# Optimization experiments

Hardware: AMD Instinct MI355X
Metric: run time of the kernel (lower is better)

The kernel has to match this reference:

```python
"""One layer of a hybrid decoder trunk with parallel head groups (Hymba-style).

x: (BATCH, SEQ, D_MODEL) float32 -> returns (BATCH, SEQ, D_MODEL).
Layer:
  h   = RMSNorm_pre(x)
  [q_a|k_a|v_a|q_b|k_b|v_b] = h @ W_in          (one combined projection)
  y_a = sliding-window GQA with learned sinks + ALiBi (8 q heads, 2 kv heads, window 128)
  y_b = differential attention + ALiBi (4 heads, dual 64-d q/k, 128-d v, learned lambda)
  x   = x + RMSNorm_post(concat(y_a, y_b) @ W_out)
  x   = x + RMSNorm_post(W_down(gelu(g) * v)), [g|v] = causal_dwconv3(RMSNorm_pre(x) @ W_up)
"""
import math
import jax, jax.numpy as jnp
from jax import lax
import numpy as np

D_MODEL = 1024
BATCH = 4
SEQ = 8192
DEPTH = 1

HEAD_DIM = 64
SWA_Q_HEADS = 8
SWA_KV_HEADS = 2
SWA_GROUP = SWA_Q_HEADS // SWA_KV_HEADS
WINDOW = 128
DIFF_HEADS = 4
DIFF_V_DIM = 2 * HEAD_DIM
SWA_WIDTH = SWA_Q_HEADS * HEAD_DIM
DIFF_WIDTH = DIFF_HEADS * DIFF_V_DIM
MIX_WIDTH = SWA_WIDTH + DIFF_WIDTH
QA_COLS = SWA_Q_HEADS * HEAD_DIM
KA_COLS = SWA_KV_HEADS * HEAD_DIM
VA_COLS = SWA_KV_HEADS * HEAD_DIM
QB_COLS = DIFF_HEADS * 2 * HEAD_DIM
KB_COLS = DIFF_HEADS * 2 * HEAD_DIM
VB_COLS = DIFF_HEADS * DIFF_V_DIM
IN_COLS = QA_COLS + KA_COLS + VA_COLS + QB_COLS + KB_COLS + VB_COLS
IN_SPLITS = (QA_COLS, QA_COLS + KA_COLS, QA_COLS + KA_COLS + VA_COLS,
             QA_COLS + KA_COLS + VA_COLS + QB_COLS,
             QA_COLS + KA_COLS + VA_COLS + QB_COLS + KB_COLS)
Q_BLOCK = 128
D_FF = 4 * D_MODEL
CONV_WIDTH = 3
EPS = 1e-6


def rms_norm(x, g):
    xf = x.astype(jnp.float32)
    xf = xf * lax.rsqrt(jnp.mean(xf * xf, axis=-1, keepdims=True) + EPS)
    return (xf * g.astype(jnp.float32)).astype(x.dtype)


def alibi_slopes(n):
    """Standard ALiBi geometric slopes for n heads, sorted steepest first."""
    def pow2(m):
        start = 2.0 ** (-8.0 / m)
        return [start ** (i + 1) for i in range(m)]
    if math.log2(n).is_integer():
        s = pow2(n)
    else:
        c = 2 ** int(math.floor(math.log2(n)))
        s = pow2(c) + pow2(2 * c)[0::2][: n - c]
    return np.array(sorted(s, reverse=True), dtype=np.float32)


def swa_sink_attention(q, k, v, sinks, slopes):
    """q: (B,S,Hq,dh); k,v: (B,S,Hkv,dh); sinks, slopes: (Hq,). Returns (B,S,Hq*dh)."""
    B, S = q.shape[0], q.shape[1]
    nb = S // WINDOW
    qb = q.reshape(B, nb, WINDOW, SWA_KV_HEADS, SWA_GROUP, HEAD_DIM)
    kb = k.reshape(B, nb, WINDOW, SWA_KV_HEADS, HEAD_DIM)
    vb = v.reshape(B, nb, WINDOW, SWA_KV_HEADS, HEAD_DIM)
    pad = ((0, 0), (1, 0), (0, 0), (0, 0), (0, 0))
    kk = jnp.concatenate([jnp.pad(kb, pad)[:, :-1], kb], axis=2)
    vv = jnp.concatenate([jnp.pad(vb, pad)[:, :-1], vb], axis=2)
    scores = jnp.einsum("bnqhgd,bnkhd->bnhgqk", qb, kk).astype(jnp.float32)
    scores = scores * (HEAD_DIM ** -0.5)
    qpos = jnp.arange(WINDOW)[:, None] + WINDOW
    kpos = jnp.arange(2 * WINDOW)[None, :]
    dist = qpos - kpos
    valid = (dist >= 0) & (dist < WINDOW)
    abs_k = jnp.arange(nb)[:, None, None] * WINDOW + kpos[None] - WINDOW
    valid = valid[None] & (abs_k >= 0)
    sl = slopes.reshape(SWA_KV_HEADS, SWA_GROUP)[:, :, None, None]
    scores = scores - sl * dist.astype(jnp.float32)[None, None]
    scores = jnp.where(valid[None, :, None, None], scores, -jnp.inf)
    sink = jnp.broadcast_to(
        sinks.astype(jnp.float32).reshape(1, 1, SWA_KV_HEADS, SWA_GROUP, 1, 1),
        scores.shape[:-1] + (1,))
    p = jax.nn.softmax(jnp.concatenate([scores, sink], axis=-1), axis=-1)[..., :-1]
    out = jnp.einsum("bnhgqk,bnkhd->bnqhgd", p.astype(v.dtype), vv)
    return out.reshape(B, S, SWA_Q_HEADS * HEAD_DIM)


def diff_attention(q, k, v, lam, slopes, subln_g, lambda_init):
    """q,k: (B,S,H,2,dh); v: (B,S,H,2dh); lam scalar; slopes (H,). Returns (B,S,H*2dh)."""
    B, S = q.shape[0], q.shape[1]
    nb = S // Q_BLOCK
    qb = q.reshape(B, nb, Q_BLOCK, DIFF_HEADS, 2, HEAD_DIM).transpose(1, 0, 2, 3, 4, 5)
    kpos = jnp.arange(S)

    def block(args):
        q_blk, i = args
        s = jnp.einsum("bqhmd,bkhmd->bhmqk", q_blk, k).astype(jnp.float32)
        s = s * (HEAD_DIM ** -0.5)
        dist = (i * Q_BLOCK + jnp.arange(Q_BLOCK))[:, None] - kpos[None, :]
        s = s - slopes[None, :, None, None, None] * dist.astype(jnp.float32)
        s = jnp.where(dist >= 0, s, -jnp.inf)
        p = jax.nn.softmax(s, axis=-1)
        p_diff = p[:, :, 0] - lam * p[:, :, 1]
        return jnp.einsum("bhqk,bkhe->bqhe", p_diff.astype(v.dtype), v)

    out = lax.map(block, (qb, jnp.arange(nb)))
    out = out.transpose(1, 0, 2, 3, 4).reshape(B, S, DIFF_HEADS, DIFF_V_DIM)
    out = rms_norm(out, subln_g) * (1.0 - lambda_init)
    return out.reshape(B, S, DIFF_HEADS * DIFF_V_DIM)


def conv_ffn(h, w_up, conv_w, conv_b, w_down):
    u = jnp.einsum("bsd,df->bsf", h, w_up)
    up = jnp.pad(u, ((0, 0), (CONV_WIDTH - 1, 0), (0, 0)))
    S = u.shape[1]
    c = (conv_w[0] * up[:, 0:S] + conv_w[1] * up[:, 1:S + 1]
         + conv_w[2] * up[:, 2:S + 2] + conv_b)
    g, val = jnp.split(c, 2, axis=-1)
    return jnp.einsum("bsf,fd->bsd", jax.nn.gelu(g, approximate=True) * val, w_down)


def setup_inputs(seed: int = 0) -> dict:
    key = jax.random.key(seed)
    ks = jax.random.split(key, 18)
    f32 = jnp.float32

    def nrm(k, shape, scale):
        return jax.random.normal(k, shape, f32) * scale

    def gain(k, shape):
        return 1.0 + 0.05 * jax.random.normal(k, shape, f32)

    return {
        "x": nrm(ks[0], (BATCH, SEQ, D_MODEL), 1.0),
        "attn_pre_g": gain(ks[1], (DEPTH, D_MODEL)),
        "w_in": nrm(ks[2], (DEPTH, D_MODEL, IN_COLS), D_MODEL ** -0.5),
        "swa_sinks": nrm(ks[3], (DEPTH, SWA_Q_HEADS), 0.5),
        "swa_out_g": gain(ks[4], (DEPTH, SWA_WIDTH)),
        "diff_lq1": nrm(ks[5], (DEPTH, HEAD_DIM), 0.1),
        "diff_lk1": nrm(ks[6], (DEPTH, HEAD_DIM), 0.1),
        "diff_lq2": nrm(ks[7], (DEPTH, HEAD_DIM), 0.1),
        "diff_lk2": nrm(ks[8], (DEPTH, HEAD_DIM), 0.1),
        "diff_subln_g": gain(ks[9], (DEPTH, DIFF_V_DIM)),
        "w_out": nrm(ks[10], (DEPTH, MIX_WIDTH, D_MODEL), MIX_WIDTH ** -0.5),
        "attn_post_g": gain(ks[11], (DEPTH, D_MODEL)),
        "ffn_pre_g": gain(ks[12], (DEPTH, D_MODEL)),
        "w_up": nrm(ks[13], (DEPTH, D_MODEL, 2 * D_FF), D_MODEL ** -0.5),
        "conv_w": nrm(ks[14], (DEPTH, CONV_WIDTH, 2 * D_FF), CONV_WIDTH ** -0.5),
        "conv_b": nrm(ks[15], (DEPTH, 2 * D_FF), 0.02),
        "w_down": nrm(ks[16], (DEPTH, D_FF, D_MODEL), D_FF ** -0.5),
        "ffn_post_g": gain(ks[17], (DEPTH, D_MODEL)),
    }


def reference(x, attn_pre_g, w_in, swa_sinks, swa_out_g, diff_lq1, diff_lk1, diff_lq2,
              diff_lk2, diff_subln_g, w_out, attn_post_g, ffn_pre_g, w_up, conv_w, conv_b,
              w_down, ffn_post_g):
    B, S = x.shape[0], x.shape[1]
    slopes = jnp.asarray(alibi_slopes(SWA_Q_HEADS + DIFF_HEADS))
    swa_slopes = slopes[:SWA_Q_HEADS]
    diff_slopes = slopes[SWA_Q_HEADS:]
    for layer in range(DEPTH):
        lambda_init = 0.8 - 0.6 * math.exp(-0.3 * layer)
        h = rms_norm(x, attn_pre_g[layer])
        proj = jnp.einsum("bsd,de->bse", h, w_in[layer])
        q_a, k_a, v_a, q_b, k_b, v_b = jnp.split(proj, IN_SPLITS, axis=-1)
        y_a = swa_sink_attention(
            q_a.reshape(B, S, SWA_Q_HEADS, HEAD_DIM),
            k_a.reshape(B, S, SWA_KV_HEADS, HEAD_DIM),
            v_a.reshape(B, S, SWA_KV_HEADS, HEAD_DIM),
            swa_sinks[layer], swa_slopes)
        y_a = rms_norm(y_a, swa_out_g[layer])
        lam = (jnp.exp(jnp.sum(diff_lq1[layer].astype(jnp.float32) * diff_lk1[layer].astype(jnp.float32)))
               - jnp.exp(jnp.sum(diff_lq2[layer].astype(jnp.float32) * diff_lk2[layer].astype(jnp.float32)))
               + lambda_init)
        y_b = diff_attention(
            q_b.reshape(B, S, DIFF_HEADS, 2, HEAD_DIM),
            k_b.reshape(B, S, DIFF_HEADS, 2, HEAD_DIM),
            v_b.reshape(B, S, DIFF_HEADS, DIFF_V_DIM),
            lam, diff_slopes, diff_subln_g[layer], lambda_init)
        mix = jnp.concatenate([y_a, y_b], axis=-1)
        x = x + rms_norm(jnp.einsum("bse,ed->bsd", mix, w_out[layer]), attn_post_g[layer])
        h2 = rms_norm(x, ffn_pre_g[layer])
        f = conv_ffn(h2, w_up[layer], conv_w[layer], conv_b[layer], w_down[layer])
        x = x + rms_norm(f, ffn_post_g[layer])
    return x
```

## Files before the change

kernel.hip:

```cpp
#include <hip/hip_runtime.h>
#include <hip/hip_cooperative_groups.h>
#include <hip/hip_bf16.h>
#include <cstdio>
#include <cstdint>
namespace cg = cooperative_groups;

namespace pg8 {
#define PG8_LAS __attribute__((address_space(3)))
typedef unsigned short bf16_t;
typedef short bf16x8 __attribute__((ext_vector_type(8)));
typedef float f32x4 __attribute__((ext_vector_type(4)));
typedef unsigned u32x4 __attribute__((ext_vector_type(4)));
constexpr int BM = 256, BK = 64, HALF = 128, HTB = HALF * BK * 2  , STAGE_BYTES = 8 * HTB, NXCD = 8, WGM = 8;

__host__ __device__ __forceinline__ int lds_byte(int r, int c) { const int st = (r >> 4) * 2 + (c >> 5), rr = r & 15, cc = c & 31, ob = rr * 64 + cc * 2; return st * 1024 + (ob ^ (((ob >> 9) & 1) << 5)); }
__host__ __device__ __forceinline__ void stage_rc(int b, int& R, int& C) { const int st = b / 1024, sb = b % 1024, swz = sb ^ (((sb >> 9) & 1) << 5); R = (st >> 1) * 16 + swz / 64; C = (st & 1) * 32 + (swz % 64) / 2; }
__host__ __device__ __forceinline__ int perm32(int rho) { const int n = rho >> 4, i = rho & 15; return 8 * (i >> 2) + 4 * n + (i & 3); }

struct Unit { int pm, pn; };
struct Gemm { const bf16_t* A; const bf16_t* Bt; int M, N, K; };

struct StaticOrder {
    int nM, nN, nwg, G, c;
    __host__ __device__ void init(int M, int N, int G_, int c_) { nM = M / BM; nN = N / BM; nwg = nM * nN; G = G_; c = c_; }
// ... 192 lines not shown
            } else {
            PG8_LDB(B0, 0, 0); PG8_SCHED; PG8_LDA(At, 0, 0); PG8_STAGE(PG8_SA(1, 1), a1 + hstepA, voffA);
            PG8_WAIT_L(8); PG8_BAR; PG8_WAIT_L(0); PG8_MMA(0, 0, At, B0); PG8_BAR; PG8_SCHED;
            PG8_LDB(B1, 0, 1); PG8_STAGE(PG8_SB(0, 0), b2, voffB);
            PG8_BAR; PG8_WAIT_L(0); PG8_MMA(0, 1, At, B1); PG8_BAR;
            PG8_LDA(At, 0, 1); PG8_STAGE(PG8_SA(0, 0), a2, voffA);
            PG8_BAR; PG8_WAIT_L(0); PG8_MMA(1, 0, At, B0); PG8_BAR; PG8_SCHED;
            PG8_STAGE(PG8_SB(0, 1), b2 + hstepB, voffB);
            PG8_WAIT_V(6); PG8_BAR; PG8_MMA(1, 1, At, B1); PG8_BAR;
            PG8_LDB(B0, 1, 0); PG8_SCHED; PG8_LDA(At, 1, 0); PG8_STAGE(PG8_SA(0, 1), a2 + hstepA, voffA);
            PG8_WAIT_L(8); PG8_BAR; PG8_WAIT_L(0); PG8_MMA(0, 0, At, B0); PG8_BAR; PG8_SCHED;
            PG8_LDB(B1, 1, 1); PG8_STAGE(PG8_SB(1, 0), b3, voffB);
            PG8_BAR; PG8_WAIT_L(0); PG8_MMA(0, 1, At, B1); PG8_BAR;
            PG8_LDA(At, 1, 1); PG8_STAGE(PG8_SA(1, 0), a3, voffA);
            PG8_BAR; PG8_WAIT_L(0); PG8_MMA(1, 0, At, B0); PG8_BAR; PG8_SCHED;
            PG8_STAGE(PG8_SB(1, 1), b3 + hstepB, voffB);
            PG8_WAIT_V(6); PG8_BAR; PG8_MMA(1, 1, At, B1); PG8_BAR;
            }
        }
        if constexpr (ALIGN_EPI) { if (wr == 0) PG8_BAR; }
        if constexpr (!Epi::AFTER_DRAIN) { E(acc, cur, wr, wc, fr, fq); S.done(cur); }
        if (!has_next) break;
#pragma unroll
        for (int a = 0; a < 2; ++a)
#pragma unroll
            for (int b = 0; b < 2; ++b)
#pragma unroll
                for (int m = 0; m < 4; ++m)
#pragma unroll
                    for (int n = 0; n < 2; ++n) acc[a][b][m][n] = (f32x4){0.f, 0.f, 0.f, 0.f};
        cur = nxt; cA = nA; cB = nB; ++ui;
        if constexpr (ALIGN_EPI) { if (wr == 1) PG8_BAR; }
    }
    PG8_WAIT_V(0);
    if constexpr (!ALIGN_EPI) { if (wr == 0) PG8_BAR; }
    PG8_BAR;
    if constexpr (Epi::AFTER_DRAIN) { E.fused(acc, cur, wr, wc, fr, fq, lds, wid, lane); S.done(cur); }
#undef PG8_SA
#undef PG8_SB
#undef PG8_STAGE
#undef PG8_LDA
#undef PG8_LDB
#undef PG8_MMA
#undef PG8_WAIT_V
#undef PG8_WAIT_L
#undef PG8_BAR
#undef PG8_SCHED
}
}

namespace att {
#define LAS __attribute__((address_space(3)))
typedef unsigned short bf16;
typedef short bf16x8 __attribute__((ext_vector_type(8)));
typedef short s16x4 __attribute__((ext_vector_type(4)));
typedef float f32x16 __attribute__((ext_vector_type(16)));
typedef float f32x4 __attribute__((ext_vector_type(4)));
typedef unsigned u32x4 __attribute__((ext_vector_type(4)));
typedef unsigned u32x2 __attribute__((ext_vector_type(2)));
typedef float f32x2_t __attribute__((ext_vector_type(2)));
typedef __bf16 bf16x2_t __attribute__((ext_vector_type(2)));
typedef short v4i16_t __attribute__((ext_vector_type(4)));
typedef LAS const char* lds_cptr;
constexpr int SEQ = 8192;
constexpr float LOG2E = 1.4426950408889634f;
#define MFMA32(a, b, c) __builtin_amdgcn_mfma_f32_32x32x16_bf16(a, b, c, 0, 0, 0)
__device__ __forceinline__ int crow(int r, int hi) { return (r & 3) + 8 * (r >> 2) + 4 * hi; }
__device__ __forceinline__ unsigned cvtpk(float lo, float hi) { f32x2_t v = {lo, hi}; bf16x2_t b = __builtin_convertvector(v, bf16x2_t); return __builtin_bit_cast(unsigned, b); }
__device__ __forceinline__ void glds16(const void* gsrc, unsigned lds_dst) { unsigned keep;
    asm volatile("s_mov_b32 %0, m0\n\ts_mov_b32 m0, %2\n\ts_nop 0\n\tglobal_load_lds_dwordx4 %1, off\n\ts_mov_b32 m0, %0" : "=&s"(keep) : "v"(gsrc), "s"(lds_dst) : "memory"); }
__device__ __forceinline__ s16x4 vtr(lds_cptr p) { return __builtin_bit_cast(s16x4, __builtin_amdgcn_ds_read_tr16_b64_v4i16((LAS v4i16_t*)p)); }
__device__ __forceinline__ bf16x8 kfrag(lds_cptr p) { return *(const LAS bf16x8*)p; }
#define MX3(a, b, c) __builtin_fmaxf(__builtin_fmaxf((a), (b)), (c))
__device__ __forceinline__ float half_swap_max(float m) { auto rr = __builtin_amdgcn_permlane32_swap(__float_as_uint(m), __float_as_uint(m), false, false); return __builtin_fmaxf(__uint_as_float(rr[0]), __uint_as_float(rr[1])); }
__device__ __forceinline__ float half_swap_sum(float m) { auto rr = __builtin_amdgcn_permlane32_swap(__float_as_uint(m), __float_as_uint(m), false, false); return __uint_as_float(rr[0]) + __uint_as_float(rr[1]); }
__device__ __forceinline__ float rowmax2(const f32x16& p0, const f32x16& p1) {
    float a = MX3(p0[0], p0[1], p1[0]), b = MX3(p0[2], p0[3], p1[1]); a = MX3(a, p1[2], p1[3]);
#pragma unroll
    for (int r = 4; r < 16; r += 4) { a = MX3(a, p0[r], p0[r + 1]); b = MX3(b, p0[r + 2], p0[r + 3]); a = MX3(a, p1[r], p1[r + 1]); b = MX3(b, p1[r + 2], p1[r + 3]); }
    return half_swap_max(__builtin_fmaxf(a, b)); }
#define WAIT_BAR(N) asm volatile("s_waitcnt vmcnt(" #N ") lgkmcnt(0)\n\ts_barrier" ::: "memory")
#define PKF(P, i) cvtpk(P[i], P[i + 1])

constexpr int DK_SLOT = 8192, DV_SLOT = 16384, D_LDS_K = 0, D_LDS_V = 3 * DK_SLOT;
template <int THRL>
__device__ __forceinline__ void diff_pass(int b, int h, int m, int qb, const bf16* QB, const bf16* KB, const bf16* VB, char* shm, f32x16 (&o)[4], float& l_out) {
    int tid_ = threadIdx.x; asm volatile("" : "+v"(tid_));
    const int tid = tid_, lane = tid & 63, r32 = lane & 31, hi = lane >> 5; const int wid = __builtin_amdgcn_readfirstlane(tid >> 6);
    const long rowbase = (long)b * SEQ; const int q0 = qb * 256;
    const bf16* Qw = QB + (rowbase + q0 + wid * 32) * 512 + h * 128 + m * 64;
    const char* Kt = (const char*)KB + ((size_t)((b * 4 + h) * 2 + m) * 128) * 8192 + wid * 1024 + lane * 16;
    const char* Vt = (const char*)VB + ((size_t)(b * 4 + h) * 128) * 16384 + wid * 1024 + lane * 16;
    const unsigned lds0 = (unsigned)(uintptr_t)shm;
    const unsigned kdst = lds0 + D_LDS_K + wid * 1024, vdst = lds0 + D_LDS_V + wid * 1024;
#define DMA_T(t, s) do { glds16(Kt + (size_t)(t) * 8192, (unsigned)__builtin_amdgcn_readfirstlane(kdst + (s) * DK_SLOT)); \
        glds16(Vt + (size_t)(t) * 16384, (unsigned)__builtin_amdgcn_readfirstlane(vdst + (s) * DV_SLOT)); \
        glds16(Vt + (size_t)(t) * 16384 + 8192, (unsigned)__builtin_amdgcn_readfirstlane(vdst + (s) * DV_SLOT + 8192)); } while (0)
    const lds_cptr shm3 = (lds_cptr)shm;
    const lds_cptr kp0 = shm3 + D_LDS_K + hi * 1024 + r32 * 16;
    const lds_cptr vp0 = shm3 + D_LDS_V + ((lane >> 4) & 1) * 32 + (lane & 3) * 8 + (4 * hi + ((lane & 15) >> 2)) * 64;
    const int NT = 4 * (qb + 1);
    DMA_T(0, 0); DMA_T(1, 1);
    bf16x8 qr[4];
#pragma unroll
    for (int d0 = 0; d0 < 4; ++d0) qr[d0] = *reinterpret_cast<const bf16x8*>(&Qw[(long)r32 * 512 + d0 * 16 + hi * 8]);
    const float beta = LOG2E * __builtin_amdgcn_exp2f(-(float)(5 + h));
    const float B64 = 64.f * beta, W32 = __builtin_amdgcn_exp2f(32.f * beta), Whi = hi ? __builtin_amdgcn_exp2f(4.f * beta) : 1.f;
    float Wr[16];
#pragma unroll
    for (int r = 0; r < 16; ++r) Wr[r] = __uint_as_float(__builtin_amdgcn_readfirstlane(__float_as_uint(__builtin_amdgcn_exp2f(beta * (float)((r & 3) + 8 * (r >> 2))))));
#pragma unroll
    for (int d = 0; d < 4; ++d) o[d] = f32x16{};
    float nm = 0.f, l_reg = 0.f;
    const int qrel = wid * 32 + r32;
    int slot = 0, slot2 = 2;
#pragma unroll 1
    for (int t = 0; t < NT; ++t) {
        if (t + 1 < NT) WAIT_BAR(3); else WAIT_BAR(0);
        if (t + 2 < NT) DMA_T(t + 2, slot2);
        f32x16 ci;
#pragma unroll
        for (int r = 0; r < 16; ++r) ci[r] = nm;
        f32x16 p0, p1;
        const lds_cptr kp = kp0 + slot * DK_SLOT;
        p0 = MFMA32(kfrag(kp), qr[0], ci); p1 = MFMA32(kfrag(kp + 512), qr[0], ci);
#pragma unroll
        for (int d0 = 1; d0 < 4; ++d0) { p0 = MFMA32(kfrag(kp + d0 * 2048), qr[d0], p0); p1 = MFMA32(kfrag(kp + d0 * 2048 + 512), qr[d0], p1); }
        const int jb = t - (NT - 4);
        if (jb >= 0) {
            const int kb = 64 * jb + 4 * hi;
#pragma unroll
            for (int r = 0; r < 16; ++r) { const int kv = kb + (r & 3) + 8 * (r >> 2); if (kv > qrel) p0[r] = -INFINITY; if (kv + 32 > qrel) p1[r] = -INFINITY; }
        }
        const float rm = rowmax2(p0, p1);
        const float dl = (t == 0) ? rm : ((rm > (float)THRL) ? rm : 0.f);
        const float f = (t == 0) ? 1.f : __builtin_amdgcn_exp2f(-dl);
        nm -= dl; l_reg *= f;
#pragma unroll
        for (int r = 0; r < 16; ++r) { p0[r] -= dl; p1[r] -= dl; }
        if (__any(f != 1.f)) {
#pragma unroll
            for (int d = 0; d < 4; ++d)
#pragma unroll
                for (int r = 0; r < 16; ++r) o[d][r] *= f;
        }
        float s0 = 0.f, s1 = 0.f;
#pragma unroll
        for (int r = 0; r < 16; ++r) { p0[r] = __builtin_amdgcn_exp2f(p0[r]); p1[r] = __builtin_amdgcn_exp2f(p1[r]); s0 = __builtin_fmaf(p0[r], Wr[r], s0); s1 = __builtin_fmaf(p1[r], Wr[r], s1); }
        l_reg += Whi * (s0 + W32 * s1);
        u32x4 pw[4];
        pw[0] = (u32x4){PKF(p0, 0), PKF(p0, 2), PKF(p0, 4), PKF(p0, 6)}; pw[1] = (u32x4){PKF(p0, 8), PKF(p0, 10), PKF(p0, 12), PKF(p0, 14)};
        pw[2] = (u32x4){PKF(p1, 0), PKF(p1, 2), PKF(p1, 4), PKF(p1, 6)}; pw[3] = (u32x4){PKF(p1, 8), PKF(p1, 10), PKF(p1, 12), PKF(p1, 14)};
        const lds_cptr vp = vp0 + slot * DV_SLOT;
#pragma unroll
        for (int d0 = 0; d0 < 4; ++d0) {
#pragma unroll
            for (int ks = 0; ks < 4; ++ks) {
                const s16x4 lo = vtr(vp + d0 * 4096 + ks * 1024), hv = vtr(vp + d0 * 4096 + ks * 1024 + 512);
                const bf16x8 vf = (bf16x8){lo[0], lo[1], lo[2], lo[3], hv[0], hv[1], hv[2], hv[3]};
                o[d0] = MFMA32(vf, __builtin_bit_cast(bf16x8, pw[ks]), o[d0]);
            }
            __builtin_amdgcn_sched_barrier(0);
        }
        nm += B64;
        slot = (slot == 2) ? 0 : slot + 1; slot2 = (slot2 == 2) ? 0 : slot2 + 1;
    }
    l_out = half_swap_sum(l_reg);
    WAIT_BAR(0);
#undef DMA_T
}

__device__ __forceinline__ void diff_unit(int b, int h, int qb, const bf16* QB, const bf16* KB, const bf16* VB, bf16* MIX, float* stash, float lam, const float* subg, char* shm) {
    int tid_ = threadIdx.x; asm volatile("" : "+v"(tid_));
    const int tid = tid_, lane = tid & 63, r32 = lane & 31, hi = lane >> 5; const int wid = __builtin_amdgcn_readfirstlane(tid >> 6);
    f32x16 o[4]; float l;
#pragma unroll 1
    for (int m = 0; m < 2; ++m) {
        diff_pass<6>(b, h, m, qb, QB, KB, VB, shm, o, l);
        if (m == 0) {
            const float rl = __builtin_amdgcn_rcpf(l);
            f32x4* st = (f32x4*)stash + tid * 16;
#pragma unroll
            for (int d = 0; d < 4; ++d)
#pragma unroll
                for (int g = 0; g < 4; ++g) st[d * 4 + g] = (f32x4){o[d][4 * g] * rl, o[d][4 * g + 1] * rl, o[d][4 * g + 2] * rl, o[d][4 * g + 3] * rl};
        } else {
            const float rl = lam * __builtin_amdgcn_rcpf(l);
            const f32x4* st = (const f32x4*)stash + tid * 16; float ss = 0.f;
#pragma unroll
            for (int d = 0; d < 4; ++d)
#pragma unroll
                for (int g = 0; g < 4; ++g) { const f32x4 a = st[d * 4 + g];
#pragma unroll
                    for (int e = 0; e < 4; ++e) { const float v = a[e] - o[d][4 * g + e] * rl; o[d][4 * g + e] = v; ss = __builtin_fmaf(v, v, ss); } }
            ss = half_swap_sum(ss);
            const float rs = 0.8f * __builtin_amdgcn_rsqf(ss * (1.0f / 128.0f) + 1e-6f);
            bf16* orow = MIX + ((long)b * SEQ + qb * 256 + wid * 32 + r32) * 1024 + 512 + h * 128 + 4 * hi;
#pragma unroll
            for (int d = 0; d < 4; ++d)
#pragma unroll
                for (int g = 0; g < 4; ++g) { const f32x4 gg = *(const f32x4*)(subg + 32 * d + 8 * g + 4 * hi);
                    u32x2 w; w.x = cvtpk(o[d][4 * g] * rs * gg[0], o[d][4 * g + 1] * rs * gg[1]); w.y = cvtpk(o[d][4 * g + 2] * rs * gg[2], o[d][4 * g + 3] * rs * gg[3]);
                    *(u32x2*)(orow + 32 * d + 8 * g) = w; }
        }
    }
}

__device__ __forceinline__ void swa_unit(int b, int nb, const bf16* QA, const bf16* KA, const bf16* VA, bf16* MIX, const float* sinks, const float* gain, char* shm, int ss_off) {
    int tid_ = threadIdx.x; asm volatile("" : "+v"(tid_));
    const int tid = tid_, lane = tid & 63, r32 = lane & 31, hi = lane >> 5; const int wid = __builtin_amdgcn_readfirstlane(tid >> 6);
    const long t0 = (long)b * SEQ + nb * 128;
    LAS char* sh = (LAS char*)shm;
#pragma unroll 4
    for (int i = 0; i < 16; ++i) {
        const int p = i * 512 + tid, kvh = p >> 12, rem = p & 4095, isV = rem >> 11, r2 = rem & 2047, key = r2 >> 3, c = r2 & 7;
        const bool valid = (nb > 0) || key >= 128;
        const bf16* src = (isV ? VA : KA) + (t0 - 128 + key) * 128 + kvh * 64 + c * 8;
        u32x4 v = (u32x4){0u, 0u, 0u, 0u}; if (valid) v = *(const u32x4*)src;
        const int dst = isV ? (65536 + kvh * 32768 + (c >> 2) * 16384 + (key >> 4) * 1024 + (key & 15) * 64 + (c & 3) * 16) : (kvh * 32768 + c * 4096 + key * 16);
        *(LAS u32x4*)(sh + dst) = v;
    }
    __syncthreads();
    const int hq = wid, kvh = wid >> 2;
    const float slope2 = LOG2E * __builtin_amdgcn_exp2f(-0.5f * (float)(hq + 1)), sink2 = sinks[hq] * LOG2E;
    const lds_cptr Kf = (lds_cptr)shm + kvh * 32768 + hi * 4096 + r32 * 16;
    const lds_cptr Vf = (lds_cptr)shm + 65536 + kvh * 32768 + ((lane >> 4) & 1) * 32 + (lane & 3) * 8 + (4 * hi + ((lane & 15) >> 2)) * 64;
    LAS float* SS = (LAS float*)(sh + ss_off);
    for (int i = 0; i < 4; ++i) {
        const bf16* Qw = QA + (t0 + 32 * i + r32) * 512 + hq * 64 + hi * 8;
        bf16x8 qr[4];
#pragma unroll
        for (int d0 = 0; d0 < 4; ++d0) qr[d0] = *reinterpret_cast<const bf16x8*>(Qw + d0 * 16);
        f32x16 s[5];
#pragma unroll
        for (int c5 = 0; c5 < 5; ++c5) {
            const int ch = i + c5; const lds_cptr kp = Kf + ch * 512;
            f32x16 a = f32x16{};
#pragma unroll
            for (int d0 = 0; d0 < 4; ++d0) a = MFMA32(kfrag(kp + d0 * 8192), qr[d0], a);
            const int base = 128 + 32 * i + r32 - 32 * ch - 4 * hi;
#pragma unroll
            for (int r = 0; r < 16; ++r) { const int dist = base - ((r & 3) + 8 * (r >> 2)); const int fk = 32 * ch + 4 * hi + (r & 3) + 8 * (r >> 2);
                const bool ok = dist >= 0 && dist < 128 && (nb > 0 || fk >= 128);
                a[r] = ok ? a[r] - slope2 * (float)dist : -INFINITY; }
            s[c5] = a;
        }
        float mx = sink2;
#pragma unroll
        for (int c5 = 0; c5 < 5; ++c5)
#pragma unroll
            for (int r = 0; r < 16; r += 2) mx = MX3(mx, s[c5][r], s[c5][r + 1]);
        mx = half_swap_max(mx);
// ... 171 lines not shown
__device__ __forceinline__ void xcd_barrier(const XcdBarrier& b) {
    asm volatile("s_waitcnt vmcnt(0)" ::: "memory");
    __syncthreads();
    if (threadIdx.x == 0) {
        unsigned* bar = b.bar;
        __builtin_amdgcn_s_waitcnt(0);
        unsigned nloc = b.st[0], nx = b.st[1];
        if (nloc == 0u) { xcd_barrier_complete(bar, b.x, nloc, nx); b.st[0] = nloc; b.st[1] = nx; }
        const unsigned old = xb_add(&bar[XB_XSUB(b.x)], 1u);
        const unsigned gen = old / nloc;
        if (old + 1u == (gen + 1u) * nloc) {
            __builtin_amdgcn_fence(__ATOMIC_RELEASE, "agent");
            asm volatile("s_waitcnt vmcnt(0)" ::: "memory");
            const unsigned og = xb_add(&bar[XB_TOP], 1u);
            const unsigned tg = og / nx;
            if (og + 1u == (tg + 1u) * nx) xb_add(&bar[XB_TOPGEN], 1u);
            else XB_SPIN(xb_ld(&bar[XB_TOPGEN]) == tg, bar);
            __builtin_amdgcn_fence(__ATOMIC_ACQUIRE, "agent");
            xb_add(&bar[XB_XGEN(b.x)], 1u);
            asm volatile("s_waitcnt vmcnt(0)" ::: "memory");
        } else {
            XB_SPIN(xb_ld(&bar[XB_XGEN(b.x)]) == gen, bar);
            __builtin_amdgcn_fence(__ATOMIC_ACQUIRE, "agent");
            asm volatile("s_waitcnt vmcnt(0)" ::: "memory");
        }
    }
    __syncthreads();
}

constexpr int MISC_OFF = RING_BYTES + 4096;
#define GRID_BAR() do { XcdBarrier b_; b_.bar = (unsigned*)(args.ws + WS_CTL); b_.x = xb_xcc_id(); b_.st = (volatile LAS unsigned*)((LAS unsigned char*)lds + MISC_OFF) + 8; xcd_barrier(b_); } while (0)
#define PHASE_LOCALS \
    int tid = threadIdx.x; asm volatile("" : "+v"(tid)); \
    const int lane = tid & 63, wave = __builtin_amdgcn_readfirstlane(tid >> 6); \
    int G = gridDim.x, bx = blockIdx.x; asm volatile("" : "+s"(G), "+s"(bx)); \
    const int vcu = (G % 8 == 0) ? (bx % 8) * (G / 8) + bx / 8 : bx; \
    unsigned char* ws = args.ws; asm volatile("" : "+s"(ws)); \
    const float* x = args.in[0]; \
    bf16* Wt_in = (bf16*)(ws + WS_WIN); bf16* Wt_out = (bf16*)(ws + WS_WOUT); bf16* Wt_up = (bf16*)(ws + WS_WUP); bf16* Wt_dn = (bf16*)(ws + WS_WDN); \
    bf16* XN = (bf16*)(ws + WS_XN); \
    bf16* QA = (bf16*)(ws + WS_QA); bf16* KA = (bf16*)(ws + WS_KA); bf16* VA = (bf16*)(ws + WS_VA); \
    bf16* QB = (bf16*)(ws + WS_QB); bf16* KB = (bf16*)(ws + WS_KB); bf16* VB = (bf16*)(ws + WS_VB); \
    bf16* MIX = (bf16*)(ws + WS_MIX); float* STASH = (float*)(ws + WS_STASH); \
    bf16* ORAW = (bf16*)(ws + WS_ORAW); bf16* ACT = (bf16*)(ws + WS_ACT); float* UB = (float*)(ws + WS_UB); bf16* FRAW = (bf16*)(ws + WS_FRAW); \
    LAS unsigned char* ldsl = (LAS unsigned char*)lds; \
    const int gw = vcu * NWAVES + wave, NGW = G * NWAVES; \
    (void)lane; (void)x; (void)Wt_in; (void)Wt_out; (void)Wt_up; (void)Wt_dn; (void)XN; (void)QA; (void)KA; (void)VA; (void)QB; (void)KB; (void)VB; (void)MIX; (void)STASH; (void)ORAW; (void)ACT; (void)UB; (void)FRAW; (void)ldsl; (void)gw; (void)NGW;
struct Args { const float* in[18]; float* out; unsigned char* ws; };

__global__ void __launch_bounds__(NWAVES * 64, 2) hymba_fwd(Args args) {
    extern __shared__ __attribute__((aligned(16))) unsigned char lds[];
    { volatile LAS unsigned* misc = (volatile LAS unsigned*)((LAS unsigned char*)lds + MISC_OFF); if (threadIdx.x < 32) misc[threadIdx.x] = 0u; __syncthreads();
      (void)xcd_barrier_post((unsigned*)(args.ws + WS_CTL), misc + 8); }
    PH(0) { PHASE_LOCALS
        LAS float* scr = (LAS float*)(ldsl + wave * 16384);
        constexpr int I_IN = (DM / 64) * (NPROJ / 32), I_OUT = (DM / 64) * (DM / 32), I_UP = (DM / 64) * (NUP / 32), I_DN = (DFF / 64) * (DM / 32);
        constexpr int NITEMS = I_IN + I_OUT + I_UP + I_DN;
        for (int it = gw; it < NITEMS; it += NGW) {
            int r = it;
            if (r < I_IN) { p0_transpose_item<1>(args.in[2], DM, NPROJ, Wt_in, args.in[1], scr, r, lane); continue; } r -= I_IN;
            if (r < I_OUT) { p0_transpose_item<0>(args.in[10], DM, DM, Wt_out, nullptr, scr, r, lane); continue; } r -= I_OUT;
            if (r < I_UP) { p0_transpose_item<2>(args.in[13], DM, NUP, Wt_up, args.in[12], scr, r, lane); continue; } r -= I_UP;
            p0_transpose_item<0>(args.in[16], DFF, DM, Wt_dn, nullptr, scr, r, lane);
        }
        for (int m = gw; m < MTOK; m += NGW) rms_row_to_bf16(x + (size_t)m * DM, XN + (size_t)m * DM, lane);
    }
    GRID_BAR();

    PH(1) { PHASE_LOCALS
        pg8::Gemm g{XN, Wt_in, MTOK, NPROJ, DM}; pg8::StaticOrder S; S.init(MTOK, NPROJ, G, bx);
        pg8::EpiProj E{QA, KA, VA, QB, KB, VB};
        pg8::gemm_phase<pg8::EpiProj, pg8::StaticOrder, true, true>(ldsl, g, S, E);
    }
    GRID_BAR();

    PH(2) { PHASE_LOCALS
        const float d1 = wave_sum(args.in[5][lane] * args.in[6][lane]), d2 = wave_sum(args.in[7][lane] * args.in[8][lane]);
        const float lam = __expf(d1) - __expf(d2) + 0.2f;
#ifndef ATT_NO_SWA
        REP(9) for (int u = vcu; u < BATCH * (SEQ / 128); u += G)
            att::swa_unit(u / (SEQ / 128), u % (SEQ / 128), QA, KA, VA, MIX, args.in[3], args.in[4], (char*)lds, SS_OFF);
#endif
#ifndef ATT_NO_DIFF
        for (int v = vcu; v < 256; v += G) {
            const int bh = v >> 4, s = v & 15;
            att::diff_unit(bh >> 2, bh & 3, s, QB, KB, VB, MIX, STASH + (size_t)bx * 32768, lam, args.in[9], (char*)lds);
            att::diff_unit(bh >> 2, bh & 3, 31 - s, QB, KB, VB, MIX, STASH + (size_t)bx * 32768, lam, args.in[9], (char*)lds);
        }
#endif
    }
    GRID_BAR();

    PH(3) { PHASE_LOCALS
        pg8::Gemm g{MIX, Wt_out, MTOK, DM, DM}; pg8::StaticOrder S; S.init(MTOK, DM, G, bx);
        pg8::EpiBf16<0> E{ORAW, DM, nullptr, 0, 0, 1.f};
        pg8::gemm_phase<pg8::EpiBf16<0>, pg8::StaticOrder, true, true>(ldsl, g, S, E);
    }
    GRID_BAR();
    PH(4) { PHASE_LOCALS
        for (int m = gw; m < MTOK; m += NGW) post_row<true>(ORAW + (size_t)m * DM, x + (size_t)m * DM, args.in[11], args.out + (size_t)m * DM, XN + (size_t)m * DM, lane); }
    GRID_BAR();

    PH(5) { PHASE_LOCALS
        pg8::Gemm g{XN, Wt_up, MTOK, NUP, DM}; pg8::StaticOrder S; S.init(MTOK, NUP, G, bx);
        pg8::EpiConv E{ACT, UB, args.in[14], args.in[15]};
        pg8::gemm_phase<pg8::EpiConv, pg8::StaticOrder, true, true, true>(ldsl, g, S, E);
    }
    GRID_BAR();
    PH(6) { PHASE_LOCALS
        const float* cw = args.in[14]; const float* cb = args.in[15];
        for (int it = bx * 512 + tid; it < 256 * 1024; it += G * 512) {
            const int span = it >> 10, f = (it & 1023) * 4;
            if ((span & 63) == 0) continue;
            const float* us = UB + (size_t)(span * 4) * 8192 + f; const float* up = UB + (size_t)((span - 1) * 4) * 8192 + f;
            float a0[4], a1[4];
            f32x4 cg0, cg1, cv0, cv1;
            { const f32x4 w0 = *(const f32x4*)(cw + f), w1 = *(const f32x4*)(cw + 8192 + f), w2 = *(const f32x4*)(cw + 16384 + f), bb = *(const f32x4*)(cb + f);
              const f32x4 u0 = *(const f32x4*)us, u1 = *(const f32x4*)(us + 8192), um2 = *(const f32x4*)(up + 2 * 8192), um1 = *(const f32x4*)(up + 3 * 8192);
              cg0 = bb + w2 * u0 + w1 * um1 + w0 * um2; cg1 = bb + w2 * u1 + w1 * u0 + w0 * um1; }
            { const f32x4 w0 = *(const f32x4*)(cw + 4096 + f), w1 = *(const f32x4*)(cw + 8192 + 4096 + f), w2 = *(const f32x4*)(cw + 16384 + 4096 + f), bb = *(const f32x4*)(cb + 4096 + f);
              const f32x4 u0 = *(const f32x4*)(us + 4096), u1 = *(const f32x4*)(us + 8192 + 4096), um2 = *(const f32x4*)(up + 2 * 8192 + 4096), um1 = *(const f32x4*)(up + 3 * 8192 + 4096);
              cv0 = bb + w2 * u0 + w1 * um1 + w0 * um2; cv1 = bb + w2 * u1 + w1 * u0 + w0 * um1; }
#pragma unroll
            for (int e = 0; e < 4; ++e) { a0[e] = pg8::gelu_tanh_gate(cg0[e]) * cv0[e]; a1[e] = pg8::gelu_tanh_gate(cg1[e]) * cv1[e]; }
            v2u w0; w0.x = pk2(a0[0], a0[1]); w0.y = pk2(a0[2], a0[3]); v2u w1; w1.x = pk2(a1[0], a1[1]); w1.y = pk2(a1[2], a1[3]);
            *(v2u*)(ACT + (size_t)(span * 128) * DFF + f) = w0; *(v2u*)(ACT + (size_t)(span * 128 + 1) * DFF + f) = w1;
        }
    }
    GRID_BAR();

    PH(7) { PHASE_LOCALS
        pg8::Gemm g{ACT, Wt_dn, MTOK, DM, DFF}; pg8::StaticOrder S; S.init(MTOK, DM, G, bx);
        pg8::EpiBf16<0> E{FRAW, DM, nullptr, 0, 0, 1.f};
        pg8::gemm_phase<pg8::EpiBf16<0>, pg8::StaticOrder, true, true>(ldsl, g, S, E);
    }
    GRID_BAR();
    PH(8) { PHASE_LOCALS
        for (int m = gw; m < MTOK; m += NGW) post_row<false>(FRAW + (size_t)m * DM, args.out + (size_t)m * DM, args.in[17], args.out + (size_t)m * DM, nullptr, lane); }
}

extern "C" void kernel_launch(void* const* d_in, const int* in_sizes, int n_in, void* d_out, int out_size, void* d_ws, size_t ws_size, hipStream_t stream) {
    static int grid = 0;
    if (grid == 0) {
        if (n_in != 18 || in_sizes[0] != MTOK * DM || out_size != MTOK * DM || ws_size < WS_END) {
            fprintf(stderr, "kernel_launch: unexpected problem shape (n_in %d, in0 %d, out %d, ws %zu); nothing launched\n", n_in, n_in > 0 ? in_sizes[0] : -1, out_size, ws_size); grid = -1; return; }
        int dev = 0, cus = 0, per_cu = 0;
        if (hipGetDevice(&dev) != hipSuccess || hipDeviceGetAttribute(&cus, hipDeviceAttributeMultiprocessorCount, dev) != hipSuccess) { grid = -1; return; }
        if (hipFuncSetAttribute((const void*)hymba_fwd, hipFuncAttributeMaxDynamicSharedMemorySize, LDS_BYTES) != hipSuccess) { fprintf(stderr, "kernel_launch: hipFuncSetAttribute failed\n"); grid = -1; return; }
        if (hipOccupancyMaxActiveBlocksPerMultiprocessor(&per_cu, (const void*)hymba_fwd, NWAVES * 64, LDS_BYTES) != hipSuccess || per_cu < 1) { fprintf(stderr, "kernel_launch: occupancy query says %d blocks per CU\n", per_cu); per_cu = 1; }
        (void)hipGetLastError();
        grid = cus;
    }
    if (grid < 0) return;
    if (hipMemsetAsync((char*)d_ws + WS_CTL, 0, 65536, stream) != hipSuccess) { fprintf(stderr, "kernel_launch: hipMemsetAsync failed\n"); return; }
    Args a{};
    for (int i = 0; i < 18; ++i) a.in[i] = (const float*)d_in[i];
    a.out = (float*)d_out; a.ws = (unsigned char*)d_ws;
    void* kargs[] = {&a};
    hipError_t e = hipLaunchCooperativeKernel((const void*)hymba_fwd, dim3(grid), dim3(NWAVES * 64), kargs, LDS_BYTES, stream);
    if (e != hipSuccess) fprintf(stderr, "kernel_launch: cooperative launch failed: %s (grid %d)\n", hipGetErrorString(e), grid);
}
```

Before: 1.752 ms.

## Skew half the waves in differential attention to overlap PV with QK/softmax

The differential-attention pass now uses four LDS K/V slots instead of three. Waves 4-7 run a software-pipelined schedule: each iteration does the P·V MFMAs for the previous tile, then the QK and softmax for the current one. Waves 0-3 keep the original order, so the two halves of the workgroup stagger matrix work against exp and reduction work. The running max moves out of the MFMA accumulator init and is subtracted inside the exp, and V fragment loads are explicitly double-buffered around the MFMAs. This costs more LDS and register pressure (the pw array and the extra slot) and adds a prologue and epilogue for the skewed waves.

```diff
diff --git a/kernel.hip b/kernel.hip
--- a/kernel.hip
+++ b/kernel.hip
@@ -298,11 +298,12 @@
 #define WAIT_BAR(N) asm volatile("s_waitcnt vmcnt(" #N ") lgkmcnt(0)\n\ts_barrier" ::: "memory")
 #define PKF(P, i) cvtpk(P[i], P[i + 1])
 
-constexpr int DK_SLOT = 8192, DV_SLOT = 16384, D_LDS_K = 0, D_LDS_V = 3 * DK_SLOT;
+constexpr int DK_SLOT = 8192, DV_SLOT = 16384, D_NSLOT = 4, D_LDS_K = 0, D_LDS_V = D_NSLOT * DK_SLOT;
 template <int THRL>
 __device__ __forceinline__ void diff_pass(int b, int h, int m, int qb, const bf16* QB, const bf16* KB, const bf16* VB, char* shm, f32x16 (&o)[4], float& l_out) {
     int tid_ = threadIdx.x; asm volatile("" : "+v"(tid_));
     const int tid = tid_, lane = tid & 63, r32 = lane & 31, hi = lane >> 5; const int wid = __builtin_amdgcn_readfirstlane(tid >> 6);
+    const bool late = wid >= 4;
     const long rowbase = (long)b * SEQ; const int q0 = qb * 256;
     const bf16* Qw = QB + (rowbase + q0 + wid * 32) * 512 + h * 128 + m * 64;
     const char* Kt = (const char*)KB + ((size_t)((b * 4 + h) * 2 + m) * 128) * 8192 + wid * 1024 + lane * 16;
@@ -327,63 +328,75 @@
     for (int r = 0; r < 16; ++r) Wr[r] = __uint_as_float(__builtin_amdgcn_readfirstlane(__float_as_uint(__builtin_amdgcn_exp2f(beta * (float)((r & 3) + 8 * (r >> 2))))));
 #pragma unroll
     for (int d = 0; d < 4; ++d) o[d] = f32x16{};
-    float nm = 0.f, l_reg = 0.f;
+    float mref = 0.f, l_reg = 0.f;
     const int qrel = wid * 32 + r32;
-    int slot = 0, slot2 = 2;
+    asm volatile("" :: "v"(qr[0]), "v"(qr[1]), "v"(qr[2]), "v"(qr[3]));
+    u32x4 pw[4];
+#pragma unroll
+    for (int k = 0; k < 4; ++k) pw[k] = (u32x4){0u, 0u, 0u, 0u};
+#define VLOAD(dst, d0) do { _Pragma("unroll") for (int ks = 0; ks < 4; ++ks) { dst[2 * ks] = vtr(vp + (d0) * 4096 + ks * 1024); dst[2 * ks + 1] = vtr(vp + (d0) * 4096 + ks * 1024 + 512); } } while (0)
+#define VMMA(src, d0) do { _Pragma("unroll") for (int ks = 0; ks < 4; ++ks) { const bf16x8 vf = (bf16x8){src[2 * ks][0], src[2 * ks][1], src[2 * ks][2], src[2 * ks][3], src[2 * ks + 1][0], src[2 * ks + 1][1], src[2 * ks + 1][2], src[2 * ks + 1][3]}; \
+            o[d0] = MFMA32(vf, __builtin_bit_cast(bf16x8, pw[ks]), o[d0]); } } while (0)
+#define PV_STEP(s) do { const lds_cptr vp = vp0 + (s) * DV_SLOT; s16x4 va[8], vb[8]; \
+        VLOAD(va, 0); __builtin_amdgcn_sched_barrier(0); \
+        VLOAD(vb, 1); __builtin_amdgcn_sched_barrier(0); VMMA(va, 0); __builtin_amdgcn_sched_barrier(0); \
+        VLOAD(va, 2); __builtin_amdgcn_sched_barrier(0); VMMA(vb, 1); __builtin_amdgcn_sched_barrier(0); \
+        VLOAD(vb, 3); __builtin_amdgcn_sched_barrier(0); VMMA(va, 2); __builtin_amdgcn_sched_barrier(0); \
+        VMMA(vb, 3); __builtin_amdgcn_sched_barrier(0); } while (0)
+#define QK_SM(t, s) do { \
+        const lds_cptr kp = kp0 + (s) * DK_SLOT; bf16x8 kf[8]; \
+        _Pragma("unroll") for (int d0 = 0; d0 < 4; ++d0) { kf[2 * d0] = kfrag(kp + d0 * 2048); kf[2 * d0 + 1] = kfrag(kp + d0 * 2048 + 512); } \
+        __builtin_amdgcn_sched_barrier(0); \
+        f32x16 p0 = MFMA32(kf[0], qr[0], (f32x16){}), p1 = MFMA32(kf[1], qr[0], (f32x16){}); \
+        _Pragma("unroll") for (int d0 = 1; d0 < 4; ++d0) { p0 = MFMA32(kf[2 * d0], qr[d0], p0); p1 = MFMA32(kf[2 * d0 + 1], qr[d0], p1); } \
+        const int jb = (t) - (NT - 4); \
+        if (jb >= 0) { const int kb = 64 * jb + 4 * hi;                        \
+            _Pragma("unroll") for (int r = 0; r < 16; ++r) { const int kv = kb + (r & 3) + 8 * (r >> 2); if (kv > qrel) p0[r] = -INFINITY; if (kv + 32 > qrel) p1[r] = -INFINITY; } } \
+        const float rm = rowmax2(p0, p1); \
+          \
+        const float grow = rm - mref; \
+        const float dl = ((t) == 0) ? grow : ((grow > (float)THRL) ? grow : 0.f); \
+        const float f = ((t) == 0) ? 1.f : __builtin_amdgcn_exp2f(-dl); \
+        mref += dl; l_reg *= f; \
+        if (__any(f != 1.f)) { _Pragma("unroll") for (int d = 0; d < 4; ++d) _Pragma("unroll") for (int r = 0; r < 16; ++r) o[d][r] *= f; } \
+        float s0 = 0.f, s1 = 0.f; \
+        _Pragma("unroll") for (int r = 0; r < 16; ++r) { p0[r] = __builtin_amdgcn_exp2f(p0[r] - mref); p1[r] = __builtin_amdgcn_exp2f(p1[r] - mref); s0 = __builtin_fmaf(p0[r], Wr[r], s0); s1 = __builtin_fmaf(p1[r], Wr[r], s1); } \
+        l_reg += Whi * (s0 + W32 * s1); \
+        pw[0] = (u32x4){PKF(p0, 0), PKF(p0, 2), PKF(p0, 4), PKF(p0, 6)}; pw[1] = (u32x4){PKF(p0, 8), PKF(p0, 10), PKF(p0, 12), PKF(p0, 14)}; \
+        pw[2] = (u32x4){PKF(p1, 0), PKF(p1, 2), PKF(p1, 4), PKF(p1, 6)}; pw[3] = (u32x4){PKF(p1, 8), PKF(p1, 10), PKF(p1, 12), PKF(p1, 14)}; \
+        mref -= B64;                                                           \
+    } while (0)
+    int slot = 0, slotp = D_NSLOT - 1, slot2 = 2;
+    if (!late) {
 #pragma unroll 1
-    for (int t = 0; t < NT; ++t) {
-        if (t + 1 < NT) WAIT_BAR(3); else WAIT_BAR(0);
-        if (t + 2 < NT) DMA_T(t + 2, slot2);
-        f32x16 ci;
-#pragma unroll
-        for (int r = 0; r < 16; ++r) ci[r] = nm;
-        f32x16 p0, p1;
-        const lds_cptr kp = kp0 + slot * DK_SLOT;
-        p0 = MFMA32(kfrag(kp), qr[0], ci); p1 = MFMA32(kfrag(kp + 512), qr[0], ci);
-#pragma unroll
-        for (int d0 = 1; d0 < 4; ++d0) { p0 = MFMA32(kfrag(kp + d0 * 2048), qr[d0], p0); p1 = MFMA32(kfrag(kp + d0 * 2048 + 512), qr[d0], p1); }
-        const int jb = t - (NT - 4);
-        if (jb >= 0) {
-            const int kb = 64 * jb + 4 * hi;
-#pragma unroll
-            for (int r = 0; r < 16; ++r) { const int kv = kb + (r & 3) + 8 * (r >> 2); if (kv > qrel) p0[r] = -INFINITY; if (kv + 32 > qrel) p1[r] = -INFINITY; }
-        }
-        const float rm = rowmax2(p0, p1);
-        const float dl = (t == 0) ? rm : ((rm > (float)THRL) ? rm : 0.f);
-        const float f = (t == 0) ? 1.f : __builtin_amdgcn_exp2f(-dl);
-        nm -= dl; l_reg *= f;
-#pragma unroll
-        for (int r = 0; r < 16; ++r) { p0[r] -= dl; p1[r] -= dl; }
-        if (__any(f != 1.f)) {
-#pragma unroll
-            for (int d = 0; d < 4; ++d)
-#pragma unroll
-                for (int r = 0; r < 16; ++r) o[d][r] *= f;
-        }
-        float s0 = 0.f, s1 = 0.f;
-#pragma unroll
-        for (int r = 0; r < 16; ++r) { p0[r] = __builtin_amdgcn_exp2f(p0[r]); p1[r] = __builtin_amdgcn_exp2f(p1[r]); s0 = __builtin_fmaf(p0[r], Wr[r], s0); s1 = __builtin_fmaf(p1[r], Wr[r], s1); }
-        l_reg += Whi * (s0 + W32 * s1);
-        u32x4 pw[4];
-        pw[0] = (u32x4){PKF(p0, 0), PKF(p0, 2), PKF(p0, 4), PKF(p0, 6)}; pw[1] = (u32x4){PKF(p0, 8), PKF(p0, 10), PKF(p0, 12), PKF(p0, 14)};
-        pw[2] = (u32x4){PKF(p1, 0), PKF(p1, 2), PKF(p1, 4), PKF(p1, 6)}; pw[3] = (u32x4){PKF(p1, 8), PKF(p1, 10), PKF(p1, 12), PKF(p1, 14)};
-        const lds_cptr vp = vp0 + slot * DV_SLOT;
-#pragma unroll
-        for (int d0 = 0; d0 < 4; ++d0) {
-#pragma unroll
-            for (int ks = 0; ks < 4; ++ks) {
-                const s16x4 lo = vtr(vp + d0 * 4096 + ks * 1024), hv = vtr(vp + d0 * 4096 + ks * 1024 + 512);
-                const bf16x8 vf = (bf16x8){lo[0], lo[1], lo[2], lo[3], hv[0], hv[1], hv[2], hv[3]};
-                o[d0] = MFMA32(vf, __builtin_bit_cast(bf16x8, pw[ks]), o[d0]);
-            }
-            __builtin_amdgcn_sched_barrier(0);
-        }
-        nm += B64;
-        slot = (slot == 2) ? 0 : slot + 1; slot2 = (slot2 == 2) ? 0 : slot2 + 1;
+        for (int t = 0; t < NT; ++t) {
+            if (t + 1 < NT) WAIT_BAR(3); else WAIT_BAR(0);
+            if (t + 2 < NT) DMA_T(t + 2, slot2);
+            QK_SM(t, slot);
+            PV_STEP(slot);
+            slotp = slot; slot = (slot == D_NSLOT - 1) ? 0 : slot + 1; slot2 = (slot2 == D_NSLOT - 1) ? 0 : slot2 + 1;
+        }
+    } else {
+        WAIT_BAR(3); DMA_T(2, slot2);
+        QK_SM(0, slot);
+        slotp = slot; slot = 1; slot2 = 3;
+#pragma unroll 1
+        for (int t = 1; t < NT; ++t) {
+            if (t + 1 < NT) WAIT_BAR(3); else WAIT_BAR(0);
+            if (t + 2 < NT) DMA_T(t + 2, slot2);
+            PV_STEP(slotp);
+            QK_SM(t, slot);
+            slotp = slot; slot = (slot == D_NSLOT - 1) ? 0 : slot + 1; slot2 = (slot2 == D_NSLOT - 1) ? 0 : slot2 + 1;
+        }
+        PV_STEP(slotp);
     }
     l_out = half_swap_sum(l_reg);
     WAIT_BAR(0);
 #undef DMA_T
+#undef VLOAD
+#undef VMMA
+#undef PV_STEP
+#undef QK_SM
 }
 
 __device__ __forceinline__ void diff_unit(int b, int h, int qb, const bf16* QB, const bf16* KB, const bf16* VB, bf16* MIX, float* stash, float lam, const float* subg, char* shm) {
@@ -721,7 +734,7 @@
             att::swa_unit(u / (SEQ / 128), u % (SEQ / 128), QA, KA, VA, MIX, args.in[3], args.in[4], (char*)lds, SS_OFF);
 #endif
 #ifndef ATT_NO_DIFF
-        for (int v = vcu; v < 256; v += G) {
+        REP(10) for (int v = vcu; v < 256; v += G) {
             const int bh = v >> 4, s = v & 15;
             att::diff_unit(bh >> 2, bh & 3, s, QB, KB, VB, MIX, STASH + (size_t)bx * 32768, lam, args.in[9], (char*)lds);
             att::diff_unit(bh >> 2, bh & 3, 31 - s, QB, KB, VB, MIX, STASH + (size_t)bx * 32768, lam, args.in[9], (char*)lds);
```

New measurement: 1.678 ms. -4.2%, faster.
